# Kernel optimization log

Hardware: AMD Instinct MI355X
Metric: run time of the kernel (lower is better)

The kernel has to match this reference:

```python
import math
import jax, jax.numpy as jnp
from jax import lax

D_MODEL = 1024
BATCH = 8
SEQ = 2048
DEPTH = 1
DEC_BATCH = 16
DEC_SEQ = 2048

N_META = 16
SSM_HEADS = 16
SSM_HEAD_DIM = 64
D_SSM = SSM_HEADS * SSM_HEAD_DIM
SSM_GROUPS = 2
HEADS_PER_GROUP = SSM_HEADS // SSM_GROUPS
D_STATE = 128
D_CONV = 5
D_CONV_CH = D_SSM + 2 * SSM_GROUPS * D_STATE
CHUNK = 128
META_PAD = CHUNK - N_META
MLA_HEADS = 8
QK_NOPE_DIM = 64
QK_ROPE_DIM = 32
V_HEAD_DIM = 64
Q_LORA_RANK = 384
KV_LORA_RANK = 256
D_ATTN = MLA_HEADS * V_HEAD_DIM
ROPE_THETA = 10000.0
Q_BLOCK = 128
D_MIX = D_SSM + D_ATTN
SPLIT_Z = D_SSM
SPLIT_XBC = SPLIT_Z + D_CONV_CH
SPLIT_DT = SPLIT_XBC + 2 * SSM_HEADS
SPLIT_CQ = SPLIT_DT + Q_LORA_RANK
SPLIT_CKV = SPLIT_CQ + KV_LORA_RANK
D_IN_PROJ = SPLIT_CKV + QK_ROPE_DIM
PEER_HEADS = 8
N_KEYS = 128
N_EXPERTS = N_KEYS * N_KEYS
PEER_TOPK = 16
D_KEY = 256
D_SUBKEY = D_KEY // 2
PEER_BLOCK = 256
DEEPNORM_ALPHA = (2.0 * DEPTH) ** 0.25
DEEPNORM_BETA = (8.0 * DEPTH) ** -0.25
EPS = 1e-5


def layer_norm(x, g, b):
    xf = x.astype(jnp.float32)
    mu = jnp.mean(xf, -1, keepdims=True)
    var = jnp.mean(jnp.square(xf - mu), -1, keepdims=True)
    return ((xf - mu) * lax.rsqrt(var + EPS) * g.astype(jnp.float32) + b.astype(jnp.float32)).astype(x.dtype)


def rms_norm(x, g):
    xf = x.astype(jnp.float32)
    ms = jnp.mean(jnp.square(xf), -1, keepdims=True)
    return (xf * lax.rsqrt(ms + EPS) * g.astype(jnp.float32)).astype(x.dtype)


def depthwise_conv(x, w, bias):
    c = x.shape[-1]
    y = lax.conv_general_dilated(x, w[:, None, :].astype(x.dtype), window_strides=(1,),
                                 padding=[(D_CONV // 2, D_CONV // 2)],
                                 dimension_numbers=("NWC", "WIO", "NWC"), feature_group_count=c)
    return y + bias.astype(x.dtype)


def segsum(a):
    t = a.shape[-1]
    cs = jnp.cumsum(a, -1)
    d = cs[..., :, None] - cs[..., None, :]
    mask = jnp.tril(jnp.ones((t, t), dtype=bool))
    return jnp.where(mask, d, -jnp.inf)


def ssd_chunked(xdt, da, bm, cm):
    b, lp = xdt.shape[:2]
    nc = lp // CHUNK
    x = xdt.reshape(b, nc, CHUNK, SSM_GROUPS, HEADS_PER_GROUP, SSM_HEAD_DIM)
    bc = bm.reshape(b, nc, CHUNK, SSM_GROUPS, D_STATE)
    cc = cm.reshape(b, nc, CHUNK, SSM_GROUPS, D_STATE)
    a = da.reshape(b, nc, CHUNK, SSM_GROUPS, HEADS_PER_GROUP).transpose(0, 3, 4, 1, 2)
    a_cs = jnp.cumsum(a, -1)
    lmat = jnp.exp(segsum(a))
    cb = jnp.einsum("bclgn,bcsgn->bcgls", cc, bc)
    y_diag = jnp.einsum("bcgls,bghcls,bcsghp->bclghp", cb, lmat, x)
    decay_states = jnp.exp(a_cs[..., -1:] - a_cs)
    states = jnp.einsum("bclgn,bghcl,bclghp->bcghpn", bc, decay_states, x)
    states = jnp.concatenate([jnp.zeros_like(states[:, :1]), states], axis=1)
    a_last = jnp.pad(a_cs[..., -1], ((0, 0), (0, 0), (0, 0), (1, 0)))
    chunk_decay = jnp.exp(segsum(a_last))
    new_states = jnp.einsum("bghzc,bcghpn->bzghpn", chunk_decay, states)
    prev_states = new_states[:, :-1]
    y_off = jnp.einsum("bclgn,bcghpn,bghcl->bclghp", cc, prev_states, jnp.exp(a_cs))
    return (y_diag + y_off).reshape(b, lp, SSM_GROUPS, HEADS_PER_GROUP, SSM_HEAD_DIM)


def rope_tables(pos):
    half = QK_ROPE_DIM // 2
    inv = ROPE_THETA ** (-jnp.arange(half, dtype=jnp.float32) / half)
    ang = pos[:, None] * inv[None, :]
    return jnp.cos(ang), jnp.sin(ang)


def apply_rope(x, cos, sin):
    x1, x2 = jnp.split(x, 2, axis=-1)
    return jnp.concatenate([x1 * cos - x2 * sin, x1 * sin + x2 * cos], -1).astype(x.dtype)


def block_attention(q_nope, q_rope, k_nope, k_rope, v):
    b, l, h, _ = q_nope.shape
    nb = -(-l // Q_BLOCK)
    pad = nb * Q_BLOCK - l

    def to_blocks(t):
        t = jnp.pad(t, ((0, 0), (0, pad), (0, 0), (0, 0)))
        return t.reshape(b, nb, Q_BLOCK, h, t.shape[-1]).transpose(1, 0, 2, 3, 4)

    scale = 1.0 / math.sqrt(QK_NOPE_DIM + QK_ROPE_DIM)

    def one_block(qb):
        qn, qr = qb
        s = jnp.einsum("bqhd,bkhd->bhqk", qn, k_nope) + jnp.einsum("bqhr,bkr->bhqk", qr, k_rope)
        pr = jax.nn.softmax(s.astype(jnp.float32) * scale, axis=-1)
        return jnp.einsum("bhqk,bkhd->bqhd", pr.astype(v.dtype), v)

    o = lax.map(one_block, (to_blocks(q_nope), to_blocks(q_rope)))
    return o.transpose(1, 0, 2, 3, 4).reshape(b, nb * Q_BLOCK, h, V_HEAD_DIM)[:, :l]


def pad_front(t):
    return jnp.pad(t, [(0, 0), (META_PAD, 0)] + [(0, 0)] * (t.ndim - 2))


def hybrid_mixer(h, pos, p):
    b, l, _ = h.shape
    proj = h @ p["w_in"]
    z = proj[..., :SPLIT_Z]
    xbc = proj[..., SPLIT_Z:SPLIT_XBC]
    dt_raw = proj[..., SPLIT_XBC:SPLIT_DT].astype(jnp.float32)
    c_q = proj[..., SPLIT_DT:SPLIT_CQ]
    c_kv = proj[..., SPLIT_CQ:SPLIT_CKV]
    k_rope = proj[..., SPLIT_CKV:]

    xbc = jax.nn.silu(depthwise_conv(xbc, p["conv_w"], p["conv_b"]))
    xs = xbc[..., :D_SSM].reshape(b, l, SSM_GROUPS, HEADS_PER_GROUP, SSM_HEAD_DIM)
    bm = xbc[..., D_SSM:D_SSM + SSM_GROUPS * D_STATE].reshape(b, l, SSM_GROUPS, D_STATE)
    cm = xbc[..., D_SSM + SSM_GROUPS * D_STATE:].reshape(b, l, SSM_GROUPS, D_STATE)
    gh = (SSM_GROUPS, HEADS_PER_GROUP)
    dt_f = jax.nn.softplus(dt_raw[..., :SSM_HEADS] + p["dt_bias_fwd"].astype(jnp.float32)).reshape(b, l, *gh)
    dt_b = jax.nn.softplus(dt_raw[..., SSM_HEADS:] + p["dt_bias_bwd"].astype(jnp.float32)).reshape(b, l, *gh)
    a_f = -jnp.exp(p["a_log_fwd"].astype(jnp.float32)).reshape(gh)
    a_b = -jnp.exp(p["a_log_bwd"].astype(jnp.float32)).reshape(gh)
    xs_p, bm_p, cm_p = pad_front(xs), pad_front(bm), pad_front(cm)
    dt_f_p, dt_b_p = pad_front(dt_f), pad_front(dt_b)
    y_f = ssd_chunked(xs_p * dt_f_p[..., None], dt_f_p * a_f, bm_p, cm_p)
    flip = lambda t: jnp.flip(t, axis=1)
    y_b = flip(ssd_chunked(flip(xs_p * dt_b_p[..., None]), flip(dt_b_p * a_b), flip(bm_p), flip(cm_p)))
    y = (y_f + y_b)[:, META_PAD:] + p["d_skip"].astype(jnp.float32).reshape(*gh, 1) * xs
    y = y.reshape(b, l, D_SSM).astype(h.dtype)
    y_ssm = rms_norm(y * jax.nn.silu(z), p["ssm_norm_g"])

    q = (rms_norm(c_q, p["q_norm_g"]) @ p["w_uq"]).reshape(b, l, MLA_HEADS, QK_NOPE_DIM + QK_ROPE_DIM)
    kv = (rms_norm(c_kv, p["kv_norm_g"]) @ p["w_ukv"]).reshape(b, l, MLA_HEADS, QK_NOPE_DIM + V_HEAD_DIM)
    cos, sin = rope_tables(pos)
    q_nope = q[..., :QK_NOPE_DIM]
    q_rope = apply_rope(q[..., QK_NOPE_DIM:], cos[:, None, :], sin[:, None, :])
    k_nope = kv[..., :QK_NOPE_DIM]
    v = kv[..., QK_NOPE_DIM:]
    k_rope = apply_rope(k_rope, cos, sin)
    o = block_attention(q_nope, q_rope, k_nope, k_rope, v).reshape(b, l, D_ATTN)
    y_attn = rms_norm(o.astype(h.dtype), p["attn_norm_g"])

    return jnp.concatenate([y_ssm, y_attn], axis=-1) @ p["w_out"]


def peer_ffn(h, p):
    b, l, d = h.shape
    t = b * l
    nblk = -(-t // PEER_BLOCK)
    xt = jnp.pad(h.reshape(t, d), ((0, nblk * PEER_BLOCK - t), (0, 0))).reshape(nblk, PEER_BLOCK, d)
    w_q, sub_keys, u_tab, v_tab = p["peer_w_query"], p["peer_sub_keys"], p["peer_u"], p["peer_v"]

    def block(xb):
        q = (xb @ w_q).reshape(PEER_BLOCK, PEER_HEADS, 2, D_SUBKEY)
        s1 = jnp.einsum("thd,hnd->thn", q[:, :, 0], sub_keys[0]).astype(jnp.float32)
        s2 = jnp.einsum("thd,hnd->thn", q[:, :, 1], sub_keys[1]).astype(jnp.float32)
        v1, i1 = lax.top_k(s1, PEER_TOPK)
        v2, i2 = lax.top_k(s2, PEER_TOPK)
        cand = (v1[..., :, None] + v2[..., None, :]).reshape(PEER_BLOCK, PEER_HEADS, PEER_TOPK * PEER_TOPK)
        cidx = (i1[..., :, None] * N_KEYS + i2[..., None, :]).reshape(PEER_BLOCK, PEER_HEADS, PEER_TOPK * PEER_TOPK)
        top_s, sel = lax.top_k(cand, PEER_TOPK)
        experts = jnp.take_along_axis(cidx, sel, axis=-1)
        g = jax.nn.softmax(top_s, axis=-1)
        u = jnp.take(u_tab, experts, axis=0)
        act = jax.nn.gelu(jnp.einsum("thkd,td->thk", u, xb).astype(jnp.float32), approximate=False)
        ve = jnp.take(v_tab, experts, axis=0)
        return jnp.einsum("thk,thkd->td", (g * act).astype(ve.dtype), ve)

    out = lax.map(block, xt).reshape(nblk * PEER_BLOCK, d)[:t]
    return out.reshape(b, l, d).astype(h.dtype)


def encode(x, meta_tokens, ln_in_g, ln_in_b, layer_params):
    b, s, _ = x.shape
    meta = jnp.broadcast_to(meta_tokens.astype(x.dtype)[None], (b, N_META, D_MODEL))
    h = layer_norm(jnp.concatenate([meta, x], axis=1), ln_in_g, ln_in_b)
    pos = jnp.arange(s + N_META, dtype=jnp.float32)
    for li in range(DEPTH):
        p = {k: w[li] for k, w in layer_params.items()}
        h = layer_norm(DEEPNORM_ALPHA * h + hybrid_mixer(h, pos, p), p["ln1_g"], p["ln1_b"])
        h = layer_norm(DEEPNORM_ALPHA * h + peer_ffn(h, p), p["ln2_g"], p["ln2_b"])
    return h[:, N_META:]


def setup_inputs(seed: int = 0) -> dict:
    key = jax.random.key(seed)
    ks = jax.random.split(key, 32)
    nrm = lambda k, shape, s: jax.random.normal(k, shape, jnp.float32) * s
    gain = lambda k, n: 1.0 + 0.02 * jax.random.normal(k, (DEPTH, n), jnp.float32)
    bias = lambda k, n: 0.02 * jax.random.normal(k, (DEPTH, n), jnp.float32)

    def dt_bias(k):
        dt = jnp.exp(jax.random.uniform(k, (DEPTH, SSM_HEADS), jnp.float32, math.log(1e-3), math.log(1e-1)))
        return dt + jnp.log(-jnp.expm1(-dt))

    return {
        "x_prompt": jax.random.normal(ks[0], (BATCH, SEQ, D_MODEL), jnp.float32),
        "x_sample": jax.random.normal(ks[1], (DEC_BATCH, DEC_SEQ, D_MODEL), jnp.float32),
# ... rest of the reference not shown
```

## Files before the change

### kernel.hip

```cpp
#include <hip/hip_runtime.h>
#include <hip/hip_cooperative_groups.h>
#include <cstdio>
#include <cstdint>
namespace cg = cooperative_groups;

typedef unsigned short bf16_t;
typedef short bf16x8 __attribute__((ext_vector_type(8)));
typedef float f32x4 __attribute__((ext_vector_type(4)));
typedef float f32x16 __attribute__((ext_vector_type(16)));
typedef unsigned u32x4 __attribute__((ext_vector_type(4)));
typedef unsigned u32x2 __attribute__((ext_vector_type(2)));

#define NTHREADS 512
#define LAS __attribute__((address_space(3)))
constexpr int DM = 1024;
constexpr int NSEQ = 24, SEQ = 2048, NMETA = 16, LSEQ = 2064;
constexpr int TX = NSEQ * SEQ;
constexpr int TM = TX + NMETA;
constexpr int TP = 49408;
constexpr int LP = 2176, NCH = 17, MPAD = 112;
constexpr int DINP = 3328;
constexpr float EPS = 1e-5f;
constexpr float ALPHA = 1.189207115002721f;
constexpr size_t LDS_BYTES = 160 * 1024;
// ... 1183 lines not shown
          for (int g4 = 0; g4 < 4; ++g4)
            *(u32x2*)(smem + OFF_SB + (pt * 32 + r32) * SS_ROW + (lt * 32 + g4 * 8 + 4 * hh) * 2) =
                (u32x2){pk_bf16(sacc[g4 * 4], sacc[g4 * 4 + 1]), pk_bf16(sacc[g4 * 4 + 2], sacc[g4 * 4 + 3])};
        }
        lds_barrier();
        if (last) break;
        sstore(c + c_step);
        lds_barrier();
      }
    }
  }
  lds_barrier();
}

__device__ void gate_phase(const Params& p) {
  const int lane = phase_tid() & 63, wid = phase_tid() >> 6;
  const int G = gridDim.x;
  const bool split = G >= 256 && G < NSEQ * 16;
  struct In { u32x4 y[2], z[2], y2[2], o; };
  auto load = [&](In& d, int row) {
#pragma unroll
    for (int c = 0; c < 2; ++c) {
      d.y[c] = *(const u32x4*)(p.Y + (size_t)row * 1024 + c * 512 + lane * 8);
      d.z[c] = *(const u32x4*)(p.z + (size_t)row * 1024 + c * 512 + lane * 8);
      const int item = (row >> 11) * 16 + c * 8 + (lane >> 3);
      d.y2[c] = (u32x4){0u, 0u, 0u, 0u};
      if (split && item >= G) d.y2[c] = *(const u32x4*)(p.Yb2 + ((size_t)(item - G) * SEQ + (row & (SEQ - 1))) * 64 + (lane & 7) * 8);
    }
    d.o = *(const u32x4*)(p.o + (size_t)row * 512 + lane * 8);
  };
  const int stride = gridDim.x * 8;
  int row = blockIdx.x * 8 + wid;
  In cur, nxt;
  if (row < TX) load(cur, row);
  for (; row < TX; row += stride) {
    if (row + stride < TX) load(nxt, row + stride);
    float v[16];
    float ss = 0.f;
#pragma unroll
    for (int c = 0; c < 2; ++c) {
#pragma unroll
      for (int j = 0; j < 4; ++j) {
        float a = (bflo(cur.y[c][j]) + bflo(cur.y2[c][j])) * silu_f(bflo(cur.z[c][j])), b2 = (bfhi(cur.y[c][j]) + bfhi(cur.y2[c][j])) * silu_f(bfhi(cur.z[c][j]));
        v[c * 8 + 2 * j] = a; v[c * 8 + 2 * j + 1] = b2; ss += a * a + b2 * b2;
      }
    }
    const float r = rsqrtf(wave_sum(ss) * (1.f / 1024.f) + EPS);
#pragma unroll
    for (int c = 0; c < 2; ++c) {
      const float* g = p.ssm_norm_g + c * 512 + lane * 8;
      u32x4 w;
#pragma unroll
      for (int j = 0; j < 4; ++j) w[j] = pk_bf16(v[c * 8 + 2 * j] * r * g[2 * j], v[c * 8 + 2 * j + 1] * r * g[2 * j + 1]);
      *(u32x4*)(p.ycat + (size_t)row * 1536 + c * 512 + lane * 8) = w;
    }
    {
      const u32x4 o = cur.o;
      float f[8] = {bflo(o[0]), bfhi(o[0]), bflo(o[1]), bfhi(o[1]), bflo(o[2]), bfhi(o[2]), bflo(o[3]), bfhi(o[3])};
      float s2 = 0.f;
#pragma unroll
      for (int j = 0; j < 8; ++j) s2 += f[j] * f[j];
      const float r2 = rsqrtf(wave_sum(s2) * (1.f / 512.f) + EPS);
      const float* g = p.attn_norm_g + lane * 8;
      u32x4 w;
#pragma unroll
      for (int j = 0; j < 4; ++j) w[j] = pk_bf16(f[2 * j] * r2 * g[2 * j], f[2 * j + 1] * r2 * g[2 * j + 1]);
      *(u32x4*)(p.ycat + (size_t)row * 1536 + 1024 + lane * 8) = w;
    }
    cur = nxt;
  }
}

__device__ void ln1_phase(const Params& p) {
  const int lane = phase_tid() & 63, wid = phase_tid() >> 6;
  const int stride = gridDim.x * 8;
  int row = blockIdx.x * 8 + wid;
  u32x4 nx[2];
  if (row < TX) { nx[0] = *(const u32x4*)(p.pre + (size_t)row * DM + lane * 8); nx[1] = *(const u32x4*)(p.pre + (size_t)row * DM + 512 + lane * 8); }
  for (; row < TX; row += stride) {
    const u32x4 cu[2] = {nx[0], nx[1]};
    if (row + stride < TX) { nx[0] = *(const u32x4*)(p.pre + (size_t)(row + stride) * DM + lane * 8); nx[1] = *(const u32x4*)(p.pre + (size_t)(row + stride) * DM + 512 + lane * 8); }
    float v[16];
#pragma unroll
    for (int c = 0; c < 2; ++c) {
#pragma unroll
      for (int j = 0; j < 4; ++j) { v[c * 8 + 2 * j] = bflo(cu[c][j]); v[c * 8 + 2 * j + 1] = bfhi(cu[c][j]); }
    }
    float s = 0.f;
#pragma unroll
    for (int j = 0; j < 16; ++j) s += v[j];
    const float mu = wave_sum(s) * (1.f / DM);
    float s2 = 0.f;
#pragma unroll
    for (int j = 0; j < 16; ++j) { float d = v[j] - mu; s2 += d * d; }
    const float rstd = rsqrtf(wave_sum(s2) * (1.f / DM) + EPS);
#pragma unroll
    for (int c = 0; c < 2; ++c) {
      const float* g = p.ln1_g + c * 512 + lane * 8; const float* b = p.ln1_b + c * 512 + lane * 8;
      float o[8];
#pragma unroll
      for (int j = 0; j < 8; ++j) o[j] = (v[c * 8 + j] - mu) * rstd * g[j] + b[j];
      *(u32x4*)(p.h1 + (size_t)row * DM + c * 512 + lane * 8) = pack8(o);
      float am = 0.f;
#pragma unroll
      for (int j = 0; j < 8; ++j) am = fmaxf(am, fabsf(o[j]));
      am = fmaxf(am, __builtin_bit_cast(float, __builtin_amdgcn_update_dpp(0, __builtin_bit_cast(int, am), 0x128, 0xf, 0xf, true)));
      am = fmaxf(am, __builtin_bit_cast(float, __builtin_amdgcn_update_dpp(0, __builtin_bit_cast(int, am), 0x124, 0xf, 0xf, true)));
      am = fmaxf(am, __builtin_bit_cast(float, __builtin_amdgcn_update_dpp(0, __builtin_bit_cast(int, am), 0x122, 0xf, 0xf, true)));
      am = fmaxf(am, __builtin_bit_cast(float, __builtin_amdgcn_update_dpp(0, __builtin_bit_cast(int, am), 0x121, 0xf, 0xf, true)));
      const float sc = am > 0.f ? am * (1.f / 127.f) : 1.f;
      const float inv = 1.f / sc;
      unsigned w0 = 0u, w1 = 0u;
#pragma unroll
      for (int j = 0; j < 4; ++j) {
        w0 |= ((unsigned)__float2int_rn(o[j] * inv) & 255u) << (8 * j);
        w1 |= ((unsigned)__float2int_rn(o[4 + j] * inv) & 255u) << (8 * j);
      }
      *(u32x2*)(p.h1q + (size_t)row * DM + c * 512 + lane * 8) = (u32x2){w0, w1};
      if ((lane & 15) == 0) p.sx[(size_t)row * 8 + c * 4 + (lane >> 4)] = sc;
    }
  }
}

template <bool INT8>
__device__ void quant_rows(const float* __restrict__ src, unsigned char* __restrict__ dstq, float* __restrict__ scl) {
  const int lane = phase_tid() & 63, wid = phase_tid() >> 6;
  for (int e = blockIdx.x * 8 + wid; e < 16384; e += gridDim.x * 8) {
    const float* r = src + (size_t)e * 1024 + lane * 4;
    f32x4 a[4];
#pragma unroll
    for (int j = 0; j < 4; ++j) a[j] = *(const f32x4*)(r + j * 256);
    float m = 0.f;
#pragma unroll
    for (int j = 0; j < 4; ++j)
#pragma unroll
      for (int k = 0; k < 4; ++k) m = fmaxf(m, fabsf(a[j][k]));
#pragma unroll
    for (int o = 32; o >= 1; o >>= 1) m = fmaxf(m, __shfl_xor(m, o));
    const float sc = m > 0.f ? m * (INT8 ? (1.f / 127.f) : (1.f / 240.f)) : 1.f;
    const float inv = 1.f / sc;
#pragma unroll
    for (int j = 0; j < 4; ++j) {
      unsigned w;
      if (INT8) {
        w = 0u;
#pragma unroll
        for (int k = 0; k < 4; ++k) w |= ((unsigned)__float2int_rn(a[j][k] * inv) & 255u) << (8 * k);
      } else {
        int t = __builtin_amdgcn_cvt_pk_fp8_f32(a[j][0] * inv, a[j][1] * inv, 0, false);
        t = __builtin_amdgcn_cvt_pk_fp8_f32(a[j][2] * inv, a[j][3] * inv, t, true);
        w = (unsigned)t;
      }
      *(unsigned*)(dstq + ((size_t)(j * 2 + (lane >> 5)) * 16384 + e) * 128 + (lane & 31) * 4) = w;
    }
    if (lane == 0) scl[e] = sc;
  }
}

__device__ __forceinline__ float dpp_add8(float v) {
  v += __builtin_bit_cast(float, __builtin_amdgcn_update_dpp(0, __builtin_bit_cast(int, v), 0xB1, 0xf, 0xf, true));
  v += __builtin_bit_cast(float, __builtin_amdgcn_update_dpp(0, __builtin_bit_cast(int, v), 0x4E, 0xf, 0xf, true));
  v += __builtin_bit_cast(float, __builtin_amdgcn_update_dpp(0, __builtin_bit_cast(int, v), 0x141, 0xf, 0xf, true));
  return v;
}
__device__ __forceinline__ void fp8x16_to_f32(u32x4 w, float (&f)[16]) {
#pragma unroll
  for (int j = 0; j < 4; ++j) {
    f32x2_t lo = __builtin_amdgcn_cvt_pk_f32_fp8((int)w[j], false);
    f32x2_t hi = __builtin_amdgcn_cvt_pk_f32_fp8((int)w[j], true);
    f[4 * j] = lo[0]; f[4 * j + 1] = lo[1]; f[4 * j + 2] = hi[0]; f[4 * j + 3] = hi[1];
  }
}

__device__ void peer_u_phase(const Params& p, char* smem) {
  const int lane = phase_tid() & 63, wid = phase_tid() >> 6;
  const int sg = lane >> 3, q = lane & 7;
  const int nr = gridDim.x >> 3;
  if ((int)blockIdx.x >= nr * 8) return;
  const volatile LAS unsigned* st = (const volatile LAS unsigned*)(smem + LDS_BYTES - 32);
  const bool xok = st[4] != 0u;
  const int slice = xok ? (int)st[2] : (int)(blockIdx.x & 7), rank = xok ? (int)st[3] : (int)(blockIdx.x >> 3);
  const unsigned char* Us = p.Uq + (size_t)slice * 16384 * 128 + q * 16;
  const int stride = nr * 8;
  int t = rank * 8 + wid;
  if (t >= TX) return;
  struct Ids { u32x4 e[2]; u32x4 xq; float sx; };
  auto load_ids = [&](Ids& d, int tt) {
    tt = tt < TX ? tt : TX - 1;
    const unsigned short* ep = p.experts + (size_t)tt * 128 + sg * 16;
    d.e[0] = *(const u32x4*)ep; d.e[1] = *(const u32x4*)(ep + 8);
    d.xq = *(const u32x4*)(p.h1q + (size_t)tt * DM + slice * 128 + q * 16);
    d.sx = p.sx[(size_t)tt * 8 + slice];
  };
  auto issue = [&](u32x4 (&uq)[8], const u32x4& ew) {
#pragma unroll
    for (int j = 0; j < 4; ++j) {
      uq[2 * j] = *(const u32x4*)(Us + (size_t)(ew[j] & 0xffffu) * 128);
      uq[2 * j + 1] = *(const u32x4*)(Us + (size_t)(ew[j] >> 16) * 128);
    }
  };
  auto compute = [&](const u32x4 (&uq)[8], const u32x4& xq, float sxv, float (&pdv)[8]) {
#pragma unroll
    for (int i = 0; i < 8; ++i) {
      int d = 0;
#pragma unroll
      for (int j = 0; j < 4; ++j) d = __builtin_amdgcn_sdot4((int)uq[i][j], (int)xq[j], d, false);
      d += __builtin_amdgcn_update_dpp(0, d, 0xB1, 0xf, 0xf, true);
      d += __builtin_amdgcn_update_dpp(0, d, 0x4E, 0xf, 0xf, true);
      d += __builtin_amdgcn_update_dpp(0, d, 0x141, 0xf, 0xf, true);
      pdv[i] = (float)d * sxv;
    }
  };
  auto step = [&](Ids& cur, Ids& nxt, Ids& nn, u32x4 (&P)[8], u32x4 (&Q)[8], u32x4 (&R)[8]) -> bool {
    const bool has1 = t + stride < TX;
    issue(R, nxt.e[0]);
    load_ids(nn, t + 2 * stride);
    float pa[8], pb[8];
    compute(P, cur.xq, cur.sx, pa);
    issue(P, nxt.e[1]);
    compute(Q, cur.xq, cur.sx, pb);
    if (q == 0) {
      bf16_t* dst = p.pd + ((size_t)slice * TX + t) * 128 + sg * 16;
      *(u32x4*)dst = (u32x4){pk_bf16(pa[0], pa[1]), pk_bf16(pa[2], pa[3]), pk_bf16(pa[4], pa[5]), pk_bf16(pa[6], pa[7])};
      *(u32x4*)(dst + 8) = (u32x4){pk_bf16(pb[0], pb[1]), pk_bf16(pb[2], pb[3]), pk_bf16(pb[4], pb[5]), pk_bf16(pb[6], pb[7])};
    }
    return has1;
  };
  Ids A, B, C;
  u32x4 X[8], Y[8], Z[8];
  load_ids(A, t);
  load_ids(B, t + stride);
  issue(X, A.e[0]);
  issue(Y, A.e[1]);
  for (;;) {
    if (!step(A, B, C, X, Y, Z)) break;
    t += stride;
    if (!step(B, C, A, Z, X, Y)) break;
    t += stride;
    if (!step(C, A, B, Y, Z, X)) break;
    t += stride;
  }
}

__device__ void peer_c_phase(const Params& p) {
  const size_t n4 = (size_t)TX * 128 / 4;
  const int tid = phase_tid();
  for (size_t i0 = (size_t)blockIdx.x * NTHREADS; i0 < n4; i0 += (size_t)gridDim.x * NTHREADS) {
    const size_t i = i0 + tid;
    f32x4 s = {0.f, 0.f, 0.f, 0.f};
#pragma unroll
    for (int sl = 0; sl < 8; ++sl) {
      const u32x2 w = *(const u32x2*)(p.pd + (size_t)sl * TX * 128 + i * 4);
      s[0] += bflo(w[0]); s[1] += bfhi(w[0]); s[2] += bflo(w[1]); s[3] += bfhi(w[1]);
    }
    const f32x4 g = *(const f32x4*)(p.gates + i * 4);
    const u32x2 ew = *(const u32x2*)(p.experts + i * 4);
    const int ev[4] = {(int)(ew[0] & 0xffffu), (int)(ew[0] >> 16), (int)(ew[1] & 0xffffu), (int)(ew[1] >> 16)};
    float c[4];
    float am = 0.f;
#pragma unroll
    for (int j = 0; j < 4; ++j) {
      const float d = s[j] * p.su[ev[j]];
      c[j] = g[j] * 0.5f * d * (1.f + erff(d * 0.70710678118654752f)) * p.sv[ev[j]];
      am = fmaxf(am, fabsf(c[j]));
    }
#pragma unroll
    for (int o = 16; o >= 1; o >>= 1) am = fmaxf(am, __shfl_xor(am, o));
    const float sc = am > 0.f ? am * (1.f / 240.f) : 1.f;
    const float inv = 1.f / sc;
    int w = __builtin_amdgcn_cvt_pk_fp8_f32(c[0] * inv, c[1] * inv, 0, false);
    w = __builtin_amdgcn_cvt_pk_fp8_f32(c[2] * inv, c[3] * inv, w, true);
    const size_t t = i >> 5; const int gq = (int)(i & 31);
    const int c4 = gq & 3, sgq = gq >> 2, a4 = sgq >> 2, r4 = sgq & 3;
    unsigned outw = 0u;
#pragma unroll
    for (int m = 0; m < 4; ++m) {
      const int srcl = (tid & 32) + (4 * a4 + m) * 4 + c4;
      const unsigned vm = (unsigned)__builtin_amdgcn_ds_bpermute(srcl * 4, w);
      outw |= ((vm >> (8 * r4)) & 255u) << (8 * m);
    }
    ((unsigned*)(p.cq + t * 128))[(4 * c4 + r4) * 2 + a4] = outw;
    if (gq == 0) p.csc[t] = sc;
  }
}

typedef int v2i_t __attribute__((ext_vector_type(2)));
constexpr int PV_BLK = 1024 + 32;
constexpr int PV_WAVE_LDS = 16 * PV_BLK + 512;
static_assert(8 * PV_WAVE_LDS <= 160 * 1024 - 64, "peer v lds");
__device__ void peer_v_phase(const Params& p, char* smem) {
  const int lane = phase_tid() & 63, wid = __builtin_amdgcn_readfirstlane(phase_tid() >> 6);
  const int sg = (lane >> 2) & 7, q = (lane >> 5) * 4 + (lane & 3);
  const int kg = lane >> 4;
  const int nr = gridDim.x >> 3;
  if ((int)blockIdx.x >= nr * 8) return;
  const volatile LAS unsigned* st = (const volatile LAS unsigned*)(smem + LDS_BYTES - 32);
  const bool xok = st[4] != 0u;
  const int slice = xok ? (int)st[2] : (int)(blockIdx.x & 7), rank = xok ? (int)st[3] : (int)(blockIdx.x >> 3);
  const unsigned char* Vs = p.Vq + (size_t)slice * 16384 * 128 + q * 16;
  LAS char* wb = (LAS char*)smem + wid * PV_WAVE_LDS;
  const int stride = nr * 8;
  int t = rank * 8 + wid;
  if (t >= TX) return;
  struct Ids { u32x4 e[2]; u32x2 a[4]; float sc; u32x4 xa, xb; };
  auto ldg16 = [&](u32x4& d, const void* ptr) { asm volatile("global_load_dwordx4 %0, %1, off" : "=v"(d) : "v"(ptr) : "memory"); };
  auto ldg8 = [&](u32x2& d, const void* ptr) { asm volatile("global_load_dwordx2 %0, %1, off" : "=v"(d) : "v"(ptr) : "memory"); };
  auto ldg4 = [&](float& d, const void* ptr) { asm volatile("global_load_dword %0, %1, off" : "=v"(d) : "v"(ptr) : "memory"); };
  auto load_ids = [&](Ids& d, int tt) {
    tt = tt < TX ? tt : TX - 1;
    const bf16_t* xp = p.h1 + (size_t)tt * DM + slice * 128 + (lane & 7) * 16;
    ldg16(d.xa, xp); ldg16(d.xb, xp + 8);
    const unsigned short* ep = p.experts + (size_t)tt * 128 + sg * 16;
    ldg16(d.e[0], ep); ldg16(d.e[1], ep + 8);
    const unsigned char* cp = p.cq + (size_t)tt * 128 + kg * 8;
#pragma unroll
    for (int ks = 0; ks < 4; ++ks) ldg8(d.a[ks], cp + ks * 32);
    ldg4(d.sc, p.csc + tt);
  };
  auto pin = [&](Ids& d) {
    asm volatile("" : "+v"(d.xa), "+v"(d.xb), "+v"(d.e[0]), "+v"(d.e[1]), "+v"(d.a[0]), "+v"(d.a[1]), "+v"(d.a[2]), "+v"(d.a[3]), "+v"(d.sc));
  };
  const unsigned wb_lds = (unsigned)__builtin_amdgcn_readfirstlane((int)(unsigned)(unsigned long long)wb);
  auto dma = [&](const unsigned char* gsrc, unsigned lds_dst) {
    unsigned keep;
    asm volatile("s_mov_b32 %0, m0\n\ts_mov_b32 m0, %2\n\ts_nop 0\n\tglobal_load_lds_dwordx4 %1, off\n\ts_mov_b32 m0, %0"
                 : "=&s"(keep) : "v"(gsrc), "s"(lds_dst) : "memory");
  };
  auto issue = [&](int half, const u32x4& ew) {
    asm volatile("s_waitcnt lgkmcnt(0)" ::: "memory");
#pragma unroll
    for (int j = 0; j < 4; ++j) {
      dma(Vs + (size_t)(ew[j] & 0xffffu) * 128, wb_lds + (unsigned)((half * 8 + 2 * j) * PV_BLK));
      dma(Vs + (size_t)(ew[j] >> 16) * 128, wb_lds + (unsigned)((half * 8 + 2 * j + 1) * PV_BLK));
    }
  };
  f32x4 acc[8];
  const int troff = ((lane & 15) >> 1) * 64 + (lane & 1) * 8;
  auto consume = [&](int half, const Ids& d) {
#pragma unroll
    for (int k2 = 0; k2 < 2; ++k2) {
      const u32x2 av = d.a[half * 2 + k2];
      const long a = (long)(((unsigned long long)av[1] << 32) | (unsigned long long)av[0]);
      const LAS char* blk = wb + (half * 8 + k2 * 4 + kg) * PV_BLK + troff;
#pragma unroll
      for (int nt = 0; nt < 8; ++nt) {
        const v2i_t bv = __builtin_amdgcn_ds_read_tr8_b64_v2i32((LAS v2i_t*)(blk + (nt >> 2) * 512 + (nt & 3) * 16));
        const long bl = (long)(((unsigned long long)(unsigned)bv[1] << 32) | (unsigned long long)(unsigned)bv[0]);
        acc[nt] = __builtin_amdgcn_mfma_f32_16x16x32_fp8_fp8(a, bl, acc[nt], 0, 0, 0);
      }
    }
  };
  Ids A, B, C;
  asm volatile("s_waitcnt vmcnt(0)" ::: "memory");
  load_ids(A, t);
  load_ids(B, t + stride);
  asm volatile("s_waitcnt vmcnt(0)" ::: "memory");
  pin(A); pin(B);
  issue(0, A.e[0]);
  auto step = [&](Ids& cur, Ids& nxt, Ids& nn, bool first) -> bool {
    const bool has1 = t + stride < TX;
    load_ids(nn, t + 2 * stride);
    issue(1, cur.e[1]);
#pragma unroll
    for (int nt = 0; nt < 8; ++nt) acc[nt] = (f32x4){0.f, 0.f, 0.f, 0.f};
    if (first) asm volatile("s_waitcnt vmcnt(16)" ::: "memory"); else asm volatile("s_waitcnt vmcnt(18)" ::: "memory");
    consume(0, cur);
    issue(0, nxt.e[0]);
    asm volatile("s_waitcnt vmcnt(8)" ::: "memory");
    pin(nn);
    consume(1, cur);
    LAS float* yt = (LAS float*)(wb + 16 * PV_BLK);
    if (lane < 16) {
#pragma unroll
      for (int nt = 0; nt < 8; ++nt) yt[nt * 16 + lane] = acc[nt][0];
    }
    asm volatile("s_waitcnt lgkmcnt(0)" ::: "memory");
    if (lane < 8) {
      float v[16];
#pragma unroll
      for (int j = 0; j < 4; ++j) { const f32x4 f = *(const LAS f32x4*)(yt + lane * 16 + j * 4); v[4 * j] = f[0]; v[4 * j + 1] = f[1]; v[4 * j + 2] = f[2]; v[4 * j + 3] = f[3]; }
      float xs[16];
#pragma unroll
      for (int j = 0; j < 4; ++j) { xs[2 * j] = bflo(cur.xa[j]); xs[2 * j + 1] = bfhi(cur.xa[j]); xs[8 + 2 * j] = bflo(cur.xb[j]); xs[8 + 2 * j + 1] = bfhi(cur.xb[j]); }
      bf16_t* dst = p.pre2 + (size_t)t * DM + slice * 128 + lane * 16;
      u32x4 w0, w1;
#pragma unroll
      for (int j = 0; j < 4; ++j) {
        w0[j] = pk_bf16(ALPHA * xs[2 * j] + cur.sc * v[2 * j], ALPHA * xs[2 * j + 1] + cur.sc * v[2 * j + 1]);
        w1[j] = pk_bf16(ALPHA * xs[8 + 2 * j] + cur.sc * v[8 + 2 * j], ALPHA * xs[8 + 2 * j + 1] + cur.sc * v[8 + 2 * j + 1]);
      }
      *(u32x4*)dst = w0; *(u32x4*)(dst + 8) = w1;
    }
    return has1;
  };
  if (step(A, B, C, true)) {
    t += stride;
    for (;;) {
      if (!step(B, C, A, false)) break;
      t += stride;
      if (!step(C, A, B, false)) break;
      t += stride;
      if (!step(A, B, C, false)) break;
      t += stride;
    }
  }
  asm volatile("s_waitcnt vmcnt(0)" ::: "memory");
}

__device__ void ln2_phase(const Params& p) {
  const int lane = phase_tid() & 63, wid = phase_tid() >> 6;
  const int stride = gridDim.x * 8;
  int row = blockIdx.x * 8 + wid;
  u32x2 nx[4];
  if (row < TX) {
#pragma unroll
    for (int c = 0; c < 4; ++c) nx[c] = *(const u32x2*)(p.pre2 + (size_t)row * DM + c * 256 + lane * 4); }
  for (; row < TX; row += stride) {
    float* dst = p.out + (size_t)row * DM;
    float v[16];
#pragma unroll
    for (int c = 0; c < 4; ++c) { v[c * 4] = bflo(nx[c][0]); v[c * 4 + 1] = bfhi(nx[c][0]); v[c * 4 + 2] = bflo(nx[c][1]); v[c * 4 + 3] = bfhi(nx[c][1]); }
    if (row + stride < TX) {
#pragma unroll
      for (int c = 0; c < 4; ++c) nx[c] = *(const u32x2*)(p.pre2 + (size_t)(row + stride) * DM + c * 256 + lane * 4); }
    float s = 0.f;
#pragma unroll
    for (int j = 0; j < 16; ++j) s += v[j];
    const float mu = wave_sum(s) * (1.f / DM);
    float s2 = 0.f;
#pragma unroll
    for (int j = 0; j < 16; ++j) { float d = v[j] - mu; s2 += d * d; }
    const float rstd = rsqrtf(wave_sum(s2) * (1.f / DM) + EPS);
#pragma unroll
    for (int c = 0; c < 4; ++c) {
      const f32x4 g = *(const f32x4*)(p.ln2_g + c * 256 + lane * 4), bb = *(const f32x4*)(p.ln2_b + c * 256 + lane * 4);
      f32x4 o;
#pragma unroll
      for (int j = 0; j < 4; ++j) o[j] = (v[c * 4 + j] - mu) * rstd * g[j] + bb[j];
      *(f32x4*)(dst + c * 256 + lane * 4) = o;
    }
  }
}


#define XB_TMO      128
#define XB_XCNT(j)  (256  + 64 * (j))
#define XB_XSUB(j)  (1280 + 64 * (j))
#define XB_XGEN(j)  (2304 + 64 * (j))
#define XB_TOP      3328
#define XB_TOPGEN   3392
#define XCD_BAR_WORDS 3456
#define XB_SPIN_CAP (1u << 22)
__device__ __forceinline__ unsigned xb_ld(unsigned* p)              { return __hip_atomic_load(p, __ATOMIC_RELAXED, __HIP_MEMORY_SCOPE_AGENT); }
__device__ __forceinline__ unsigned xb_add(unsigned* p, unsigned v) { return __hip_atomic_fetch_add(p, v, __ATOMIC_RELAXED, __HIP_MEMORY_SCOPE_AGENT); }
__device__ __forceinline__ unsigned xb_xcc_id() { return (unsigned)__builtin_amdgcn_s_getreg((3 << 11) | 20) & 0xFu; }
#define XB_SPIN(cond, bar) do { unsigned _sp = 0; while (cond) { __builtin_amdgcn_s_sleep(1); \
    if ((++_sp & 255u) == 0u) { if (xb_ld(&(bar)[XB_TMO])) break; if (_sp > XB_SPIN_CAP) { atomicAdd(&(bar)[XB_TMO], 1u); break; } } } } while (0)
struct XcdBarrier { unsigned* bar; unsigned x; volatile LAS unsigned* st; };
__device__ __forceinline__ XcdBarrier xcd_barrier_post(unsigned* bar, volatile LAS unsigned* st) {
  XcdBarrier b; b.bar = bar; b.x = xb_xcc_id(); b.st = st;
  if (threadIdx.x == 0) (void)xb_add(&bar[XB_XCNT(b.x)], 1u);
  return b;
}
__device__ __forceinline__ void xcd_barrier_complete(unsigned* bar, unsigned x, unsigned& nloc, unsigned& nx) {
  const unsigned G = gridDim.x * gridDim.y * gridDim.z;
  unsigned sum, cnt, mine, sp = 0u;
  for (;;) {
    sum = 0u; cnt = 0u; mine = 0u;
#pragma unroll
    for (unsigned j = 0; j < 16; ++j) { const unsigned c = xb_ld(&bar[XB_XCNT(j)]); sum += c; cnt += (c > 0u) ? 1u : 0u; mine = (j == x) ? c : mine; }
    if (sum == G) break;
    __builtin_amdgcn_s_sleep(1);
    if ((++sp & 255u) == 0u) { if (xb_ld(&bar[XB_TMO])) break; if (sp > XB_SPIN_CAP) { atomicAdd(&bar[XB_TMO], 1u); break; } }
  }
  nloc = mine > 0u ? mine : 1u; nx = cnt > 0u ? cnt : 1u;
}
__device__ __forceinline__ void xcd_barrier(const XcdBarrier& b) {
  asm volatile("s_waitcnt vmcnt(0)" ::: "memory");
  __syncthreads();
  if (threadIdx.x == 0) {
    unsigned* bar = b.bar;
    __builtin_amdgcn_s_waitcnt(0);
    unsigned nloc = b.st[0], nx = b.st[1];
    if (nloc == 0u) { xcd_barrier_complete(bar, b.x, nloc, nx); b.st[0] = nloc; b.st[1] = nx; }
    const unsigned old = xb_add(&bar[XB_XSUB(b.x)], 1u);
    const unsigned gen = old / nloc;
    if (old + 1u == (gen + 1u) * nloc) {
      __builtin_amdgcn_fence(__ATOMIC_RELEASE, "agent");
      asm volatile("s_waitcnt vmcnt(0)" ::: "memory");
      const unsigned og = xb_add(&bar[XB_TOP], 1u);
      const unsigned tg = og / nx;
      if (og + 1u == (tg + 1u) * nx) xb_add(&bar[XB_TOPGEN], 1u);
      else XB_SPIN(xb_ld(&bar[XB_TOPGEN]) == tg, bar);
      __builtin_amdgcn_fence(__ATOMIC_ACQUIRE, "agent");
      xb_add(&bar[XB_XGEN(b.x)], 1u);
      asm volatile("s_waitcnt vmcnt(0)" ::: "memory");
    } else {
      XB_SPIN(xb_ld(&bar[XB_XGEN(b.x)]) == gen, bar);
      __builtin_amdgcn_fence(__ATOMIC_ACQUIRE, "agent");
      asm volatile("s_waitcnt vmcnt(0)" ::: "memory");
    }
  }
  __syncthreads();
}

template <int PH>
__device__ __forceinline__ void run_phase(const Params& p, char* smem) {
  if constexpr (PH == 0) {
    transpose_convert(p.w_in, p.WinT, 1024, 3264, DINP, smem);
    transpose_convert(p.w_uq, p.WuqT, 384, 768, 768, smem);
    for (int i = blockIdx.x * NTHREADS + threadIdx.x; i < 512 * 256; i += gridDim.x * NTHREADS) {
      const int j = i >> 8, k = i & 255;
      const float* src = p.w_ukv + (size_t)k * 1024 + (j >> 6) * 128 + (j & 63);
      p.WkT[i] = f2bf(src[0]); p.WvT[i] = f2bf(src[64]);
    }
    transpose_convert(p.w_out, p.WoutT, 1536, 1024, 1024, smem);
    fold_peer(p, smem);
    ln_in_phase(p);
  } else if constexpr (PH == 1) {
    pg8::run(smem, p.h0, p.WinT, TP, DINP, 1024, pg8::EpiBf16S{p.z, 1024, 1024, p.xbc_raw, 1536, 2560, p.rest, 768});
  } else if constexpr (PH == 2) {
    conv_phase(p, smem);
    token_phase(p);
    dt_phase(p);
  } else if constexpr (PH == 3) {
    pg8::run(smem, p.cqn, p.WuqT, TX, 768, 384, pg8::EpiBf16S{p.q, 768, 1 << 30, nullptr, 0, 1 << 30, nullptr, 0});
    pg8::run(smem, p.ckvn, p.WkT, TP, 512, 256, pg8::EpiBf16S{p.Kb, 512, 1 << 30, nullptr, 0, 1 << 30, nullptr, 0});
    pg8::run(smem, p.WvT, p.ckvn, 512, TP, 256, pg8::EpiBf16S{p.vT, TP, 1 << 30, nullptr, 0, 1 << 30, nullptr, 0});
  } else if constexpr (PH == 4) {
    attn_phase(p, smem);
  } else if constexpr (PH == 5) {
    ssd_phase(p, smem);
  } else if constexpr (PH == 6) {
    gate_phase(p);
  } else if constexpr (PH == 7) {
    pg8::run(smem, p.ycat, p.WoutT, TX, 1024, 1536, pg8::EpiOutRes{p.pre, p.h0});
  } else if constexpr (PH == 8) {
    ln1_phase(p);
    quant_rows<true>(p.peer_u, p.Uq, p.su);
    quant_rows<false>(p.peer_v, p.Vq, p.sv);
  } else if constexpr (PH == 9) {
    pg8::run_drained(smem, p.h1, p.WpT, TX, 2048, 1024, pg8::EpiPeerScore{p.experts, p.gates});
  } else if constexpr (PH == 11) {
    peer_u_phase(p, smem);
  } else if constexpr (PH == 12) {
    peer_c_phase(p);
  } else if constexpr (PH == 13) {
    peer_v_phase(p, smem);
  } else if constexpr (PH == 14) {
    ln2_phase(p);
  } else if constexpr (PH == 15) {
    ssd_diag_phase(p, smem);
  }
}

__global__ void __launch_bounds__(NTHREADS) mega_kernel(Params p) {
  extern __shared__ __attribute__((aligned(16))) char smem[];
  cg::grid_group grid = cg::this_grid();
  volatile LAS unsigned* st = (volatile LAS unsigned*)(smem + LDS_BYTES - 32);
  if (threadIdx.x == 0) {
    st[0] = 0u; st[1] = 0u;
    const unsigned xcc = xb_xcc_id();
    st[2] = xcc; st[3] = xb_add(&p.bar[xcc], 1u);
  }
  __syncthreads();
  XcdBarrier xb = xcd_barrier_post(p.bar, st);
  run_phase<0>(p, smem); grid.sync();
  if (threadIdx.x == 0) {
    unsigned ok = (gridDim.x & 7u) == 0u ? 1u : 0u;
    for (unsigned j = 0; j < 16; ++j) { const unsigned c = xb_ld(&p.bar[j]); if (c != (j < 8 ? gridDim.x >> 3 : 0u)) ok = 0u; }
    st[4] = ok;
  }
  __syncthreads();
  run_phase<1>(p, smem); xcd_barrier(xb);
  run_phase<2>(p, smem); xcd_barrier(xb);
  run_phase<15>(p, smem); xcd_barrier(xb);
  run_phase<5>(p, smem); xcd_barrier(xb);
  run_phase<3>(p, smem); xcd_barrier(xb);
  run_phase<4>(p, smem); xcd_barrier(xb);
  run_phase<6>(p, smem); xcd_barrier(xb);
  run_phase<7>(p, smem); xcd_barrier(xb);
  run_phase<8>(p, smem); xcd_barrier(xb);
  run_phase<9>(p, smem); xcd_barrier(xb);
  run_phase<11>(p, smem); xcd_barrier(xb);
  run_phase<12>(p, smem); xcd_barrier(xb);
  run_phase<13>(p, smem); xcd_barrier(xb);
  run_phase<14>(p, smem);
}

extern "C" void kernel_launch(void* const* d_in, const int* in_sizes, int n_in,
                              void* d_out, int out_size, void* d_ws, size_t ws_size,
                              hipStream_t stream) {
  Params p{};
  const float** in = (const float**)&p.x_prompt;
  for (int i = 0; i < 28; ++i) in[i] = (const float*)d_in[i];
  p.out = (float*)d_out;
  char* ws = (char*)d_ws;
  size_t off = 0;
  auto take = [&](size_t bytes) { char* r = ws + off; off += (bytes + 255) & ~(size_t)255; return r; };
  p.h0 = (bf16_t*)take((size_t)TP * 1024 * 2);
  p.WinT = (bf16_t*)take((size_t)DINP * 1024 * 2);
  p.WuqT = (bf16_t*)take((size_t)768 * 384 * 2);
  p.WkT = (bf16_t*)take((size_t)512 * 256 * 2);
  p.WvT = (bf16_t*)take((size_t)512 * 256 * 2);
  p.WoutT = (bf16_t*)take((size_t)1024 * 1536 * 2);
  p.WpT = (bf16_t*)take((size_t)2048 * 1024 * 2);
  char* zreg = take((size_t)TP * 1024 * 2);
  char* r1 = take((size_t)TP * 1536 * 2);
  char* r2 = take((size_t)TP * 768 * 2);
  p.cqn = (bf16_t*)take((size_t)TP * 384 * 2);
  p.ckvn = (bf16_t*)take((size_t)TP * 256 * 2);
  p.kr = (bf16_t*)take((size_t)TP * 32 * 2);
  p.dtv = (float*)take((size_t)NSEQ * 2 * 16 * LP * 4);
  p.Pv = (float*)take((size_t)NSEQ * 2 * 16 * LP * 4);
  p.Atot = (float*)take((size_t)NSEQ * 2 * 16 * NCH * 4);
  p.bar = (unsigned*)take((size_t)XCD_BAR_WORDS * 4);
  if (off > ws_size) { fprintf(stderr, "workspace too small: need %zu have %zu\n", off, ws_size); return; }
  p.z = (bf16_t*)zreg;
  p.xbc_raw = (bf16_t*)r1;
  p.rest = (bf16_t*)r2;
  char* dout = (char*)d_out;
  p.XT = (bf16_t*)dout;
  p.Cm = (bf16_t*)(dout + (size_t)NSEQ * NCH * 16 * 64 * 128 * 2);
  p.Bm = p.Cm + (size_t)NSEQ * LP * 256;
  p.BmT = p.Bm + (size_t)NSEQ * LP * 256;
  p.pre = (bf16_t*)d_out;
  p.Kb = (bf16_t*)dout;
  p.vT = p.Kb + (size_t)TP * 512;
  p.o = p.vT + (size_t)512 * TP;
  p.Y = (bf16_t*)r1;
  p.Yb2 = p.Y + (size_t)TX * 1024;
  p.q = (bf16_t*)r2;
  p.ycat = (bf16_t*)r2;
  p.h1 = p.h0;
  p.Uq = (unsigned char*)zreg;
  p.Vq = p.Uq + (size_t)8 * 16384 * 128;
  p.su = (float*)(p.Vq + (size_t)8 * 16384 * 128);
  p.sv = p.su + 16384;
  p.sx = p.sv + 16384;
  p.h1q = (unsigned char*)(p.sx + (size_t)TX * 8);
  p.pd = (bf16_t*)d_out;
  p.cq = (unsigned char*)r2;
  p.csc = (float*)(r2 + (size_t)8 * 1024 * 1024);
  p.pre2 = (bf16_t*)(r2 + (size_t)16 * 1024 * 1024);
  p.experts = (unsigned short*)(r1 + (size_t)TX * 256 * 4);
  p.gates = (float*)(r1 + (size_t)TX * 256 * 4 + (size_t)TX * 128 * 4);

  static int grid_blocks = 0;
  if (!grid_blocks) {
    int dev = 0, cus = 0, per_cu = 0;
    (void)hipGetDevice(&dev);
    (void)hipDeviceGetAttribute(&cus, hipDeviceAttributeMultiprocessorCount, dev);
    (void)hipFuncSetAttribute((const void*)mega_kernel, hipFuncAttributeMaxDynamicSharedMemorySize, (int)LDS_BYTES);
    (void)hipOccupancyMaxActiveBlocksPerMultiprocessor(&per_cu, mega_kernel, NTHREADS, LDS_BYTES);
    if (per_cu > 1) per_cu = 1;
    grid_blocks = cus * per_cu;
  }
  (void)hipMemsetAsync(p.bar, 0, (size_t)XCD_BAR_WORDS * 4, stream);
  void* args[] = {&p};
  hipError_t e = hipLaunchCooperativeKernel((void*)mega_kernel, dim3(grid_blocks), dim3(NTHREADS), args, LDS_BYTES, stream);
  if (e != hipSuccess) fprintf(stderr, "cooperative launch failed: %s (grid %d)\n", hipGetErrorString(e), grid_blocks);
}
```

Baseline: 2.907 ms.

## Replace async global-to-LDS DMA with register-staged PEER value loads

The PEER value phase stops using inline-asm global_load_lds DMA with hand-placed waitcnt counts. It now loads expert value rows into rotating register buffers (three sets of eight 16-byte vectors) and writes them to LDS just before each MFMA consume, leaving the compiler to schedule the waits. The residual h1 loads move out of the prefetched index struct and are loaded directly each step. This costs many extra VGPRs and an explicit LDS write pass, and risks lower occupancy or the compiler serialising loads that the manual pipeline used to overlap.

```diff
diff --git a/kernel.hip b/kernel.hip
--- a/kernel.hip
+++ b/kernel.hip
@@ -1509,37 +1509,26 @@
   const int stride = nr * 8;
   int t = rank * 8 + wid;
   if (t >= TX) return;
-  struct Ids { u32x4 e[2]; u32x2 a[4]; float sc; u32x4 xa, xb; };
-  auto ldg16 = [&](u32x4& d, const void* ptr) { asm volatile("global_load_dwordx4 %0, %1, off" : "=v"(d) : "v"(ptr) : "memory"); };
-  auto ldg8 = [&](u32x2& d, const void* ptr) { asm volatile("global_load_dwordx2 %0, %1, off" : "=v"(d) : "v"(ptr) : "memory"); };
-  auto ldg4 = [&](float& d, const void* ptr) { asm volatile("global_load_dword %0, %1, off" : "=v"(d) : "v"(ptr) : "memory"); };
+  struct Ids { u32x4 e[2]; u32x2 a[4]; float sc; };
   auto load_ids = [&](Ids& d, int tt) {
     tt = tt < TX ? tt : TX - 1;
-    const bf16_t* xp = p.h1 + (size_t)tt * DM + slice * 128 + (lane & 7) * 16;
-    ldg16(d.xa, xp); ldg16(d.xb, xp + 8);
     const unsigned short* ep = p.experts + (size_t)tt * 128 + sg * 16;
-    ldg16(d.e[0], ep); ldg16(d.e[1], ep + 8);
+    d.e[0] = *(const u32x4*)ep; d.e[1] = *(const u32x4*)(ep + 8);
     const unsigned char* cp = p.cq + (size_t)tt * 128 + kg * 8;
 #pragma unroll
-    for (int ks = 0; ks < 4; ++ks) ldg8(d.a[ks], cp + ks * 32);
-    ldg4(d.sc, p.csc + tt);
+    for (int ks = 0; ks < 4; ++ks) d.a[ks] = *(const u32x2*)(cp + ks * 32);
+    d.sc = p.csc[tt];
   };
-  auto pin = [&](Ids& d) {
-    asm volatile("" : "+v"(d.xa), "+v"(d.xb), "+v"(d.e[0]), "+v"(d.e[1]), "+v"(d.a[0]), "+v"(d.a[1]), "+v"(d.a[2]), "+v"(d.a[3]), "+v"(d.sc));
+  auto issue = [&](u32x4 (&vq)[8], const u32x4& ew) {
+#pragma unroll
+    for (int j = 0; j < 4; ++j) {
+      vq[2 * j] = *(const u32x4*)(Vs + (size_t)(ew[j] & 0xffffu) * 128);
+      vq[2 * j + 1] = *(const u32x4*)(Vs + (size_t)(ew[j] >> 16) * 128);
+    }
   };
-  const unsigned wb_lds = (unsigned)__builtin_amdgcn_readfirstlane((int)(unsigned)(unsigned long long)wb);
-  auto dma = [&](const unsigned char* gsrc, unsigned lds_dst) {
-    unsigned keep;
-    asm volatile("s_mov_b32 %0, m0\n\ts_mov_b32 m0, %2\n\ts_nop 0\n\tglobal_load_lds_dwordx4 %1, off\n\ts_mov_b32 m0, %0"
-                 : "=&s"(keep) : "v"(gsrc), "s"(lds_dst) : "memory");
-  };
-  auto issue = [&](int half, const u32x4& ew) {
-    asm volatile("s_waitcnt lgkmcnt(0)" ::: "memory");
-#pragma unroll
-    for (int j = 0; j < 4; ++j) {
-      dma(Vs + (size_t)(ew[j] & 0xffffu) * 128, wb_lds + (unsigned)((half * 8 + 2 * j) * PV_BLK));
-      dma(Vs + (size_t)(ew[j] >> 16) * 128, wb_lds + (unsigned)((half * 8 + 2 * j + 1) * PV_BLK));
-    }
+  auto commit = [&](int half, const u32x4 (&vq)[8]) {
+#pragma unroll
+    for (int j = 0; j < 8; ++j) *(LAS u32x4*)(wb + (half * 8 + j) * PV_BLK + lane * 16) = vq[j];
   };
   f32x4 acc[8];
   const int troff = ((lane & 15) >> 1) * 64 + (lane & 1) * 8;
@@ -1557,24 +1546,18 @@
       }
     }
   };
-  Ids A, B, C;
-  asm volatile("s_waitcnt vmcnt(0)" ::: "memory");
-  load_ids(A, t);
-  load_ids(B, t + stride);
-  asm volatile("s_waitcnt vmcnt(0)" ::: "memory");
-  pin(A); pin(B);
-  issue(0, A.e[0]);
-  auto step = [&](Ids& cur, Ids& nxt, Ids& nn, bool first) -> bool {
+  auto step = [&](Ids& cur, Ids& nxt, Ids& nn, u32x4 (&P)[8], u32x4 (&Q)[8], u32x4 (&R)[8]) -> bool {
     const bool has1 = t + stride < TX;
+    issue(R, nxt.e[0]);
     load_ids(nn, t + 2 * stride);
-    issue(1, cur.e[1]);
+    const bf16_t* xp = p.h1 + (size_t)t * DM + slice * 128 + (lane & 7) * 16;
+    const u32x4 xa = *(const u32x4*)xp, xb = *(const u32x4*)(xp + 8);
 #pragma unroll
     for (int nt = 0; nt < 8; ++nt) acc[nt] = (f32x4){0.f, 0.f, 0.f, 0.f};
-    if (first) asm volatile("s_waitcnt vmcnt(16)" ::: "memory"); else asm volatile("s_waitcnt vmcnt(18)" ::: "memory");
+    commit(0, P);
     consume(0, cur);
-    issue(0, nxt.e[0]);
-    asm volatile("s_waitcnt vmcnt(8)" ::: "memory");
-    pin(nn);
+    issue(P, nxt.e[1]);
+    commit(1, Q);
     consume(1, cur);
     LAS float* yt = (LAS float*)(wb + 16 * PV_BLK);
     if (lane < 16) {
@@ -1588,7 +1571,7 @@
       for (int j = 0; j < 4; ++j) { const f32x4 f = *(const LAS f32x4*)(yt + lane * 16 + j * 4); v[4 * j] = f[0]; v[4 * j + 1] = f[1]; v[4 * j + 2] = f[2]; v[4 * j + 3] = f[3]; }
       float xs[16];
 #pragma unroll
-      for (int j = 0; j < 4; ++j) { xs[2 * j] = bflo(cur.xa[j]); xs[2 * j + 1] = bfhi(cur.xa[j]); xs[8 + 2 * j] = bflo(cur.xb[j]); xs[8 + 2 * j + 1] = bfhi(cur.xb[j]); }
+      for (int j = 0; j < 4; ++j) { xs[2 * j] = bflo(xa[j]); xs[2 * j + 1] = bfhi(xa[j]); xs[8 + 2 * j] = bflo(xb[j]); xs[8 + 2 * j + 1] = bfhi(xb[j]); }
       bf16_t* dst = p.pre2 + (size_t)t * DM + slice * 128 + lane * 16;
       u32x4 w0, w1;
 #pragma unroll
@@ -1600,18 +1583,20 @@
     }
     return has1;
   };
-  if (step(A, B, C, true)) {
+  Ids A, B, C;
+  u32x4 X[8], Y[8], Z[8];
+  load_ids(A, t);
+  load_ids(B, t + stride);
+  issue(X, A.e[0]);
+  issue(Y, A.e[1]);
+  for (;;) {
+    if (!step(A, B, C, X, Y, Z)) break;
     t += stride;
-    for (;;) {
-      if (!step(B, C, A, false)) break;
-      t += stride;
-      if (!step(C, A, B, false)) break;
-      t += stride;
-      if (!step(A, B, C, false)) break;
-      t += stride;
-    }
-  }
-  asm volatile("s_waitcnt vmcnt(0)" ::: "memory");
+    if (!step(B, C, A, Z, X, Y)) break;
+    t += stride;
+    if (!step(C, A, B, Y, Z, X)) break;
+    t += stride;
+  }
 }
 
 __device__ void ln2_phase(const Params& p) {
```

Measured after the change: 2.894 ms. About the same (-0.5%).
